# Performance work log

Hardware: AMD Instinct MI355X
Metric: run time of the kernel (lower is better)

Reference implementation:

```python
import functools
import jax, jax.numpy as jnp
from jax import lax
import numpy as np

D_MODEL = 1024
BATCH = 32
SEQ = 256
DEPTH = 2
DEC_BATCH = 2
DEC_SEQ = 1024
PAST_LEN = 256

GRID_W = 64
DH = 64
H_A = 8
KV_A = 2
H_B = 8
H_C = 8
H_D = 8
KV_D = 2
D_MIX_EVEN = (H_A + H_B) * DH
D_MIX_ODD = (H_C + H_D) * DH
D_FF = 2816
ADA_CHUNKS = 9
QBLOCK = 128
MLSTM_CHUNK = 64
NA_KH = 8
NA_KW = 16
NA_SLAB = 2 * NA_KW
SWA_WIN = 128
ROPE_THETA = 10000.0
ROPE_FREQS = DH // 4
ATTN_SCALE = DH ** -0.5
NEG_INF = -1e30
EPS = 1e-6
EVEN_SIZES = (H_A * DH, KV_A * DH, KV_A * DH, H_B * DH, H_B * DH, H_B * DH, 4 * H_B, H_B * DH)
ODD_SIZES = (H_C * DH, H_C * DH, H_C * DH, H_D * DH, KV_D * DH, KV_D * DH)


def rms_norm(x, g):
    xf = x.astype(jnp.float32)
    y = xf * lax.rsqrt(jnp.mean(xf * xf, axis=-1, keepdims=True) + EPS)
    return (y * g.astype(jnp.float32)).astype(x.dtype)


def modulate(h, shift, scale):
    return h * (1 + scale) + shift


def adaln(cond, w, b):
    m = jax.nn.silu(cond) @ w + b
    m = m.reshape(-1, 1, ADA_CHUNKS, D_MODEL)
    return [m[:, :, i] for i in range(ADA_CHUNKS)]


def swiglu(h, w_in, w_out):
    g, u = jnp.split(h @ w_in, 2, axis=-1)
    return (jax.nn.silu(g) * u) @ w_out


def split_cols(p, sizes):
    return jnp.split(p, np.cumsum(sizes)[:-1].tolist(), axis=-1)


def axial_rope(L, dtype):
    t = jnp.arange(L)
    pos = jnp.stack([t // GRID_W, t % GRID_W], axis=-1).astype(jnp.float32)
    freqs = ROPE_THETA ** (-jnp.arange(ROPE_FREQS, dtype=jnp.float32) / ROPE_FREQS)
    ang = (pos[:, :, None] * freqs).reshape(L, 2 * ROPE_FREQS)
    return jnp.cos(ang)[:, None, :].astype(dtype), jnp.sin(ang)[:, None, :].astype(dtype)


def apply_rope(x, cos, sin):
    x1, x2 = jnp.split(x, 2, axis=-1)
    return jnp.concatenate([x1 * cos - x2 * sin, x2 * cos + x1 * sin], axis=-1)


def attend_dense(q, k, v, sink=None):
    B, L, H, dh = q.shape
    KV = k.shape[2]
    G = H // KV
    nb = L // QBLOCK
    qb = q.reshape(B, nb, QBLOCK, KV, G, dh).swapaxes(0, 1)

    def block(qblk):
        s = jnp.einsum('bqkgd,bskd->bkgqs', qblk, k).astype(jnp.float32) * ATTN_SCALE
        if sink is None:
            p = jax.nn.softmax(s, axis=-1)
        else:
            sk = jnp.broadcast_to(sink.astype(jnp.float32).reshape(KV, G, 1, 1), s.shape[:-1] + (1,))
            p = jax.nn.softmax(jnp.concatenate([sk, s], axis=-1), axis=-1)[..., 1:]
        return jnp.einsum('bkgqs,bskd->bqkgd', p.astype(v.dtype), v)

    o = lax.map(block, qb)
    return o.swapaxes(0, 1).reshape(B, L, H * dh)


def swa_latent(q, k, v, k_ctx, v_ctx, sink):
    B, L, H, dh = q.shape
    KV = k.shape[2]
    G = H // KV
    nb = L // QBLOCK
    span = QBLOCK + 2 * SWA_WIN
    pad = ((0, 0), (SWA_WIN, SWA_WIN), (0, 0), (0, 0))
    kidx = jnp.arange(nb)[:, None] * QBLOCK + jnp.arange(span)[None, :]
    kb = jnp.pad(k, pad)[:, kidx]
    vb = jnp.pad(v, pad)[:, kidx]
    qb = q.reshape(B, nb, QBLOCK, KV, G, dh)
    s_loc = jnp.einsum('bnqkgd,bnskd->bnkgqs', qb, kb).astype(jnp.float32) * ATTN_SCALE
    qpos = jnp.arange(L).reshape(nb, QBLOCK)
    kpos = kidx - SWA_WIN
    ok = ((kpos[:, None, :] >= 0) & (kpos[:, None, :] < L)
          & (jnp.abs(kpos[:, None, :] - qpos[:, :, None]) <= SWA_WIN))
    s_loc = jnp.where(ok[None, :, None, None], s_loc, NEG_INF)
    s_ctx = jnp.einsum('bnqkgd,bskd->bnkgqs', qb, k_ctx).astype(jnp.float32) * ATTN_SCALE
    sk = jnp.broadcast_to(sink.astype(jnp.float32).reshape(1, 1, KV, G, 1, 1), s_ctx.shape[:-1] + (1,))
    p = jax.nn.softmax(jnp.concatenate([sk, s_ctx, s_loc], axis=-1), axis=-1).astype(v.dtype)
    P = k_ctx.shape[1]
    o = (jnp.einsum('bnkgqs,bskd->bnqkgd', p[..., 1:1 + P], v_ctx)
         + jnp.einsum('bnkgqs,bnskd->bnqkgd', p[..., 1 + P:], vb))
    return o.reshape(B, L, H * dh)


def na_latent(q, k, v, k_ctx, v_ctx, rpb):
    B, L, H, dh = q.shape
    rows = L // GRID_W
    kh = min(NA_KH, rows)
    ncb = GRID_W // NA_KW
    r = jnp.arange(rows)
    row_idx = jnp.clip(r - kh // 2, 0, rows - kh)[:, None] + jnp.arange(kh)[None, :]
    qcol = jnp.arange(GRID_W).reshape(ncb, NA_KW)
    col_idx = (jnp.clip(jnp.arange(ncb) * NA_KW - NA_KW // 2, 0, GRID_W - NA_SLAB)[:, None]
               + jnp.arange(NA_SLAB)[None, :])
    win_start = jnp.clip(qcol - NA_KW // 2, 0, GRID_W - NA_KW)
    col_ok = ((col_idx[:, None, :] >= win_start[..., None])
              & (col_idx[:, None, :] < win_start[..., None] + NA_KW))
    mask = jnp.broadcast_to(col_ok[:, :, None, :], (ncb, NA_KW, kh, NA_SLAB)).reshape(ncb, NA_KW, kh * NA_SLAB)
    gi = row_idx[:, None, :, None]
    gj = col_idx[None, :, None, :]
    kg = k.reshape(B, rows, GRID_W, H, dh)[:, gi, gj].reshape(B, rows, ncb, kh * NA_SLAB, H, dh)
    vg = v.reshape(B, rows, GRID_W, H, dh)[:, gi, gj].reshape(B, rows, ncb, kh * NA_SLAB, H, dh)
    qg = q.reshape(B, rows, ncb, NA_KW, H, dh)
    s_win = jnp.einsum('brnqhd,brnshd->brnhqs', qg, kg).astype(jnp.float32) * ATTN_SCALE
    dy = row_idx - r[:, None] + (NA_KH - 1)
    dx = jnp.clip(col_idx[:, None, :] - qcol[..., None] + (NA_KW - 1), 0, 2 * NA_KW - 2)
    bias = rpb.astype(jnp.float32)[:, dy[:, None, None, :, None], dx[None, :, :, None, :]]
    bias = bias.transpose(1, 2, 0, 3, 4, 5).reshape(rows, ncb, H, NA_KW, kh * NA_SLAB)
    s_win = jnp.where(mask[None, None, :, None], s_win + bias[None], NEG_INF)
    s_ctx = jnp.einsum('brnqhd,bshd->brnhqs', qg, k_ctx).astype(jnp.float32) * ATTN_SCALE
    p = jax.nn.softmax(jnp.concatenate([s_ctx, s_win], axis=-1), axis=-1).astype(v.dtype)
    P = k_ctx.shape[1]
    o = (jnp.einsum('brnhqs,bshd->brnqhd', p[..., :P], v_ctx)
         + jnp.einsum('brnhqs,brnshd->brnqhd', p[..., P:], vg))
    return o.reshape(B, L, H * dh)


def mlstm_scan(q, k, v, i_pre, f_pre, C0, n0, m0):
    B, L, H, dh = q.shape
    nc = L // MLSTM_CHUNK
    f32 = jnp.float32

    def chunks(a):
        return a.astype(f32).reshape((B, nc, MLSTM_CHUNK) + a.shape[2:]).swapaxes(0, 1)

    xs = (chunks(q), chunks(k) * (dh ** -0.5), chunks(v), chunks(i_pre),
          chunks(jax.nn.log_sigmoid(f_pre.astype(f32))))
    tri = jnp.tril(jnp.ones((MLSTM_CHUNK, MLSTM_CHUNK), dtype=bool))

    def step(carry, xc):
        C, n, m = carry
        qc, kc, vc, li, lf = xc
        li = li.swapaxes(1, 2)
        b = jnp.cumsum(lf.swapaxes(1, 2), axis=-1)
        d = jnp.where(tri, b[..., :, None] - b[..., None, :] + li[..., None, :], -jnp.inf)
        inter = b + m[..., None]
        mt = jnp.maximum(inter, d.max(axis=-1))
        w = jnp.exp(d - mt[..., None]) * jnp.einsum('bthd,bshd->bhts', qc, kc)
        w_inter = jnp.exp(inter - mt)
        num = (jnp.einsum('bhts,bshd->bhtd', w, vc)
               + w_inter[..., None] * jnp.einsum('bthk,bhkv->bhtv', qc, C))
        den = w.sum(axis=-1) + w_inter * jnp.einsum('bthk,bhk->bht', qc, n)
        h = num / jnp.maximum(jnp.abs(den), jnp.exp(-mt))[..., None]
        b_last = b[..., -1]
        dec = b_last[..., None] - b + li
        m_new = jnp.maximum(b_last + m, dec.max(axis=-1))
        ws = jnp.exp(dec - m_new[..., None])
        wc = jnp.exp(b_last + m - m_new)
        C_new = wc[..., None, None] * C + jnp.einsum('bhs,bshk,bshv->bhkv', ws, kc, vc)
        n_new = wc[..., None] * n + jnp.einsum('bhs,bshk->bhk', ws, kc)
        return (C_new, n_new, m_new), h.swapaxes(1, 2)

    (C, n, m), hs = lax.scan(step, (C0.astype(f32), n0.astype(f32), m0.astype(f32)), xs)
    return hs.swapaxes(0, 1).reshape(B, L, H, dh), C, n, m


def mlstm_bidir(qb, kb, vb, gates, ob, head_g, C0, n0, m0):
    B, L = qb.shape[:2]
    flip = lambda a: a[:, ::-1]
    hf, Cf, nf, mf = mlstm_scan(qb, kb, vb, gates[:, :, 0], gates[:, :, 1], C0[:, 0], n0[:, 0], m0[:, 0])
    hb, Cb, nb_, mb = mlstm_scan(flip(qb), flip(kb), flip(vb), flip(gates[:, :, 2]), flip(gates[:, :, 3]),
                                 C0[:, 1], n0[:, 1], m0[:, 1])
    h = (hf + flip(hb)).astype(qb.dtype)
    y = jax.nn.sigmoid(ob) * rms_norm(h, head_g.reshape(H_B, DH)).reshape(B, L, H_B * DH)
    return y, jnp.stack([Cf, Cb], axis=1), jnp.stack([nf, nb_], axis=1), jnp.stack([mf, mb], axis=1)


def even_project(h, w_in, qk_g, gate_b):
    B, L, _ = h.shape
    qa, ka, va, qb, kb, vb, gates, ob = split_cols(h @ w_in, EVEN_SIZES)
    qa = rms_norm(qa.reshape(B, L, H_A, DH), qk_g[0])
    ka = rms_norm(ka.reshape(B, L, KV_A, DH), qk_g[1])
    va = va.reshape(B, L, KV_A, DH)
    heads = lambda a: a.reshape(B, L, H_B, DH)
    gates = (gates + gate_b).reshape(B, L, 4, H_B)
    return qa, ka, va, heads(qb), heads(kb), heads(vb), gates, ob


def even_mixer_context(h, params):
    w_in, w_out, qk_g, gate_b, head_g = params
    B = h.shape[0]
    qa, ka, va, qb, kb, vb, gates, ob = even_project(h, w_in, qk_g, gate_b)
    ya = attend_dense(qa, ka, va)
    C0 = jnp.zeros((B, 2, H_B, DH, DH), jnp.float32)
    n0 = jnp.zeros((B, 2, H_B, DH), jnp.float32)
    m0 = jnp.zeros((B, 2, H_B), jnp.float32)
    yb, C, n, m = mlstm_bidir(qb, kb, vb, gates, ob, head_g, C0, n0, m0)
    return jnp.concatenate([ya, yb], axis=-1) @ w_out, (ka, va, C, n, m)


def even_mixer_latent(h, params, cache):
    w_in, w_out, qk_g, gate_b, head_g = params
    k_ctx, v_ctx, C0, n0, m0 = cache
    L = h.shape[1]
    qa, ka, va, qb, kb, vb, gates, ob = even_project(h, w_in, qk_g, gate_b)
    cos, sin = axial_rope(L, qa.dtype)
    qa, ka = apply_rope(qa, cos, sin), apply_rope(ka, cos, sin)
    ya = attend_dense(qa, jnp.concatenate([k_ctx.astype(ka.dtype), ka], axis=1),
                      jnp.concatenate([v_ctx.astype(va.dtype), va], axis=1))
    yb = mlstm_bidir(qb, kb, vb, gates, ob, head_g, C0, n0, m0)[0]
    return jnp.concatenate([ya, yb], axis=-1) @ w_out, ()

# ... rest of the reference not shown
```

## Files before the change

### kernel.hip

```cpp
#include <hip/hip_runtime.h>
#include <hip/hip_cooperative_groups.h>
#include <cstdio>
namespace cg = cooperative_groups;

#ifndef REP_MASK
#define REP_MASK 0
#endif
#ifndef SINGLE_LAUNCH
#define SINGLE_LAUNCH 1
#endif

typedef unsigned short u16;
typedef __attribute__((ext_vector_type(8))) short bf16x8;
typedef __attribute__((ext_vector_type(4))) float f32x4;
typedef __attribute__((ext_vector_type(4))) unsigned u32x4;
#define LAS __attribute__((address_space(3)))

constexpr int D = 1024, NCTX = 8192, MTOK = 10240;
constexpr int DFF = 2816, NFF = 5632;
constexpr int P0N = 2848, P0P = 3072, P1N = 2304;
constexpr int PSTR = 2944;
constexpr float EPS = 1e-6f;

enum { I_XP = 0, I_XS, I_C0K, I_C0V, I_SC, I_SN, I_SM, I_NAK, I_NAV, I_SWK, I_SWV, I_C, I_CCTX, I_NF,
// ... 268 lines not shown
    const float4* g = (const float4*)(p->in[I_L0 + L_NORM]);
    for (int row = blockIdx.x * 8 + w; row < MTOK; row += gridDim.x * 8) {
      const float4* src = (row < NCTX) ? (const float4*)(p->in[I_XP] + (size_t)row * D) : (const float4*)(p->in[I_XS] + (size_t)(row - NCTX) * D);
      float4* xr = (float4*)(x + (size_t)row * D);
      const float4* sc = (const float4*)(mod + (size_t)cond_of(row) * 9216 + 1024);
      float ss = 0.f;
#pragma unroll
      for (int i = 0; i < 4; ++i) {
        int q = lane + i * 64;
        float4 v = src[q];
        ss += v.x * v.x + v.y * v.y + v.z * v.z + v.w * v.w;
        xr[q] = v;
        float4 gg = g[q], s2 = sc[q];
        uint2 o = make_uint2(pack2(v.x * (gg.x * (1.f + s2.x)), v.y * (gg.y * (1.f + s2.y))), pack2(v.z * (gg.z * (1.f + s2.z)), v.w * (gg.w * (1.f + s2.w))));
        *(uint2*)(xn + (size_t)row * D + q * 4) = o;
      }
      ss = wave_sum(ss);
      if (lane == 0) rowss[row] = ss;
    }
  }
}

__device__ __forceinline__ void final_phase(CP p) {
  const int tid = get_tid(), lane = tid & 63, w = tid >> 6;
  float* x = p->out + O_X;
  const float* rowss = (const float*)(p->ws + OFF_ROWSS) + 6 * MTOK;
  const float4* g = (const float4*)p->in[I_NF];
  for (int row = blockIdx.x * 8 + w; row < MTOK; row += gridDim.x * 8) {
    float4* xr = (float4*)(x + (size_t)row * D);
    const float rstd = rsqrtf(rowss[row] * (1.f / 1024.f) + EPS);
#pragma unroll
    for (int i = 0; i < 4; ++i) {
      int q = lane + i * 64;
      float4 v = xr[q], gg = g[q];
      xr[q] = make_float4(v.x * rstd * gg.x, v.y * rstd * gg.y, v.z * rstd * gg.z, v.w * rstd * gg.w);
    }
  }
}

enum { EPI_SWIGLU = 0, EPI_RESID = 1, EPI_MIX0 = 2, EPI_MIX1 = 3 };
constexpr int BM = 256, BK = 64, HALF = 128, HT = HALF * BK, NXCD = 8, WGM = 8;

__device__ __forceinline__ int lds_byte(int r, int c) {
  int st = (r >> 4) * 2 + (c >> 5), rr = r & 15, cc = c & 31, ob = rr * 64 + cc * 2;
  return st * 1024 + (ob ^ (((ob >> 9) & 1) << 5));
}
__device__ __forceinline__ void stage_rc(int b, int& R, int& C) {
  int st = b / 1024, sb = b % 1024, swz = sb ^ (((sb >> 9) & 1) << 5);
  R = (st >> 1) * 16 + swz / 64; C = (st & 1) * 32 + (swz % 64) / 2;
}

template <int EPI>
__device__ __forceinline__ void gemm256_tile(CP p, const u16* A, const u16* Bt, const int K,
                                             const int brow, const int bcol, int l, int gchunk, float coef, int nid, u16* shm, const int tid) {
#define SWZ_LANE() ([]() { unsigned ln = __builtin_amdgcn_mbcnt_hi(~0u, __builtin_amdgcn_mbcnt_lo(~0u, 0u)); asm volatile("" : "+v"(ln)); \
    unsigned ob = (ln & 15u) * 64u + (ln >> 4) * 16u; return ob ^ (((ob >> 9) & 1u) << 5); }())
#define SAI(b, h) ((b) * 2 + (h))
#define SBI(b, h) (4 + (b) * 2 + (h))
#define STAGE(PI, BASE, br, kt) do { \
    const char* _gb = (const char*)(BASE) + ((long)(br) * K + (long)(kt) * BK) * 2; \
    char* _lp = (char*)shm + (PI) * (HT * 2) + wave_lds; \
    __builtin_amdgcn_global_load_lds((const unsigned*)(_gb + voff0), (LAS unsigned*)(_lp), 16, 0, 0); \
    __builtin_amdgcn_global_load_lds((const unsigned*)(_gb + (long)K * 128 + voff0), (LAS unsigned*)(_lp + 8192), 16, 0, 0); } while (0)
#define LDA(dst, PI) do { unsigned _o = SWZ_LANE() + a_uni; asm volatile("" : "+v"(_o)); _o &= 0x23F0u; \
    _Pragma("unroll") for (int m = 0; m < 4; ++m) _Pragma("unroll") for (int k = 0; k < 2; ++k) \
      dst[m][k] = *reinterpret_cast<const bf16x8*>((const char*)shm + (PI) * (HT * 2) + m * 2048 + k * 1024 + _o); } while (0)
#define LDB(dst, PI) do { unsigned _o = SWZ_LANE() + b_uni; asm volatile("" : "+v"(_o)); _o &= 0x33F0u; \
    _Pragma("unroll") for (int n = 0; n < 2; ++n) _Pragma("unroll") for (int k = 0; k < 2; ++k) \
      dst[n][k] = *reinterpret_cast<const bf16x8*>((const char*)shm + (PI) * (HT * 2) + n * 2048 + k * 1024 + _o); } while (0)
#define MMA(ai, bj, At_, Bt_) do { __builtin_amdgcn_s_setprio(1); \
    _Pragma("unroll") for (int m = 0; m < 4; ++m) _Pragma("unroll") for (int n = 0; n < 2; ++n) _Pragma("unroll") for (int k = 0; k < 2; ++k) \
      acc[ai][bj][m][n] = __builtin_amdgcn_mfma_f32_16x16x32_bf16(At_[m][k], Bt_[n][k], acc[ai][bj][m][n], 0, 0, 0); \
    __builtin_amdgcn_s_setprio(0); } while (0)
#define WAIT_V(n) asm volatile("s_waitcnt vmcnt(" #n ")" ::: "memory")
#define WAIT_L(n) asm volatile("s_waitcnt lgkmcnt(" #n ")" ::: "memory")
#define BAR __builtin_amdgcn_s_barrier()
#define SCHED __builtin_amdgcn_sched_barrier(0)
  const int wid = __builtin_amdgcn_readfirstlane(tid >> 6), lane = tid & 63, wr = wid >> 2, wc = wid & 3, fr = lane & 15, fq = lane >> 4;
  const int wave_lds = (wid & 7) * 1024;
  unsigned voff0;
  { int r_, c_; stage_rc(tid * 16, r_, c_); voff0 = (unsigned)(r_ * K + c_) * 2u; }
  const unsigned a_uni = (unsigned)(wr * 8192), b_uni = (unsigned)(wc * 4096);
  f32x4 acc[2][2][4][2];
#pragma unroll
  for (int a = 0; a < 2; ++a)
#pragma unroll
    for (int b = 0; b < 2; ++b)
#pragma unroll
      for (int m = 0; m < 4; ++m)
#pragma unroll
        for (int n = 0; n < 2; ++n) acc[a][b][m][n] = (f32x4){0.f, 0.f, 0.f, 0.f};
  bf16x8 At[4][2], B0[2][2], B1[2][2];
  const int nt = K / BK;
  WAIT_V(0);
  __syncthreads();
  STAGE(SBI(0, 0), Bt, bcol, 0); STAGE(SAI(0, 0), A, brow, 0);
  STAGE(SBI(0, 1), Bt, bcol + HALF, 0); STAGE(SAI(0, 1), A, brow + HALF, 0);
  if (wr == 1) BAR;
  WAIT_V(4); BAR;
  STAGE(SBI(1, 0), Bt, bcol, 1); STAGE(SAI(1, 0), A, brow, 1); STAGE(SBI(1, 1), Bt, bcol + HALF, 1);
  WAIT_V(6); BAR;
  for (int t = 0; t < nt - 2; t += 2) {
    LDB(B0, SBI(0, 0)); SCHED; LDA(At, SAI(0, 0)); STAGE(SAI(1, 1), A, brow + HALF, t + 1);
    WAIT_L(8); BAR; WAIT_L(0); MMA(0, 0, At, B0); BAR; SCHED;
    LDB(B1, SBI(0, 1)); STAGE(SBI(0, 0), Bt, bcol, t + 2);
    BAR; WAIT_L(0); MMA(0, 1, At, B1); BAR;
    LDA(At, SAI(0, 1)); STAGE(SAI(0, 0), A, brow, t + 2);
    BAR; WAIT_L(0); MMA(1, 0, At, B0); BAR; SCHED;
    STAGE(SBI(0, 1), Bt, bcol + HALF, t + 2);
    WAIT_V(6); BAR; MMA(1, 1, At, B1); BAR;
    LDB(B0, SBI(1, 0)); SCHED; LDA(At, SAI(1, 0)); STAGE(SAI(0, 1), A, brow + HALF, t + 2);
    WAIT_L(8); BAR; WAIT_L(0); MMA(0, 0, At, B0); BAR; SCHED;
    LDB(B1, SBI(1, 1)); STAGE(SBI(1, 0), Bt, bcol, t + 3);
    BAR; WAIT_L(0); MMA(0, 1, At, B1); BAR;
    LDA(At, SAI(1, 1)); STAGE(SAI(1, 0), A, brow, t + 3);
    BAR; WAIT_L(0); MMA(1, 0, At, B0); BAR; SCHED;
    STAGE(SBI(1, 1), Bt, bcol + HALF, t + 3);
    WAIT_V(6); BAR; MMA(1, 1, At, B1); BAR;
  }
  { LDB(B0, SBI(0, 0)); LDA(At, SAI(0, 0)); STAGE(SAI(1, 1), A, brow + HALF, nt - 1);
    BAR; WAIT_L(0); MMA(0, 0, At, B0); BAR;
    LDB(B1, SBI(0, 1)); BAR; WAIT_L(0); MMA(0, 1, At, B1); BAR;
    LDA(At, SAI(0, 1)); WAIT_V(4); BAR; WAIT_L(0); MMA(1, 0, At, B0); MMA(1, 1, At, B1); BAR; }
  { LDB(B0, SBI(1, 0)); LDA(At, SAI(1, 0)); WAIT_V(2); BAR; WAIT_L(0); MMA(0, 0, At, B0); BAR;
    LDB(B1, SBI(1, 1)); WAIT_V(0); BAR; WAIT_L(0); MMA(0, 1, At, B1); BAR;
    LDA(At, SAI(1, 1)); BAR; WAIT_L(0); MMA(1, 0, At, B0); MMA(1, 1, At, B1); BAR; }
  if (wr == 0) BAR;
#undef SAI
#undef SWZ_LANE
#undef SBI
#undef STAGE
#undef LDA
#undef LDB
#undef MMA
#undef WAIT_V
#undef WAIT_L
#undef BAR
#undef SCHED
  if (EPI == EPI_SWIGLU) {
    u16* H = (u16*)(p->ws + OFF_HP);
    const int hcl = wc * 32 + fr;
    const int hc0 = (bcol >> 1) + hcl;
    const float* rowss = (const float*)(p->ws + OFF_ROWSS) + (size_t)nid * MTOK;
    const float* bias = (const float*)(p->ws + OFF_BIAS) + (size_t)(nid * 3 + cond_of(brow)) * NFF;
    float bg[2], bu[2];
#pragma unroll
    for (int n = 0; n < 2; ++n) { bg[n] = bias[hc0 + n * 16]; bu[n] = bias[DFF + hc0 + n * 16]; }
    u16* Hs = shm;
#pragma unroll
    for (int ai = 0; ai < 2; ++ai)
#pragma unroll
      for (int m = 0; m < 4; ++m)
#pragma unroll
        for (int j = 0; j < 4; ++j) {
          const int rl = ai * 128 + wr * 64 + m * 16 + fq * 4 + j;
          const float rstd = rsqrtf(rowss[brow + rl] * (1.f / 1024.f) + EPS);
#pragma unroll
          for (int n = 0; n < 2; ++n) {
            float g = acc[ai][0][m][n][j] * rstd + bg[n], u = acc[ai][1][m][n][j] * rstd + bu[n];
            float h = g / (1.f + __expf(-g)) * u;
            Hs[rl * 136 + hcl + n * 16] = f2bf(h);
          }
        }
    __syncthreads();
#pragma unroll
    for (int i = 0; i < 8; ++i) {
      const int q = tid + 512 * i, r = q >> 4, c = q & 15;
      const u32x4 v = *(const u32x4*)(Hs + r * 136 + c * 8);
      *(u32x4*)(H + (size_t)(brow + r) * DFF + (bcol >> 1) + c * 8) = v;
    }
  } else if (EPI == EPI_RESID) {
    float* x = p->out + O_X;
    const float* mod = (const float*)(p->ws + OFF_MOD);
    u16* xn = (u16*)(p->ws + OFF_XN);
    float* rowss = (float*)(p->ws + OFF_ROWSS) + (size_t)nid * MTOK;
    const int cnd = cond_of(brow);
    const bool has_next = nid < 6;
    const int ln = (nid % 6) / 3, wn = nid % 3;
    const int col4 = bcol + lane * 4;
    float4 gt4 = *(const float4*)(mod + (l * 3 + cnd) * 9216 + gchunk * 1024 + col4);
    gt4.x *= coef; gt4.y *= coef; gt4.z *= coef; gt4.w *= coef;
    float4 gs4 = make_float4(0.f, 0.f, 0.f, 0.f);
    if (has_next) {
      const float4 ng = *(const float4*)(p->in[(ln ? I_L1 : I_L0) + L_NORM] + wn * 1024 + col4);
      const float4 sc = *(const float4*)(mod + (ln * 3 + cnd) * 9216 + (3 * wn + 1) * 1024 + col4);
      gs4 = make_float4(ng.x * (1.f + sc.x), ng.y * (1.f + sc.y), ng.z * (1.f + sc.z), ng.w * (1.f + sc.w));
    }
    float* Cs = (float*)shm;
    float4 xv0[16], xv1[16];
#pragma unroll
    for (int i = 0; i < 16; ++i) xv0[i] = *(const float4*)(x + (size_t)(brow + wid + 8 * i) * D + col4);
// ... 329 lines not shown
        }
      }
    } else if (lt >= 0 && d.mode == 2) {
      const int off = d.a0 + lt * 64 - half * 64;
#pragma unroll
      for (int j = 0; j < 4; ++j)
#pragma unroll
        for (int n = 0; n < 4; ++n) {
          int dd = off + (n * 16 + fr) - ((w & 3) * 16 + fq * 4 + j);
          bool ok = (dd <= 128) && (dd >= -128);
          sv[j][n] = ok ? sv[j][n] : -1e30f;
        }
    }
#pragma unroll
    for (int j = 0; j < 4; ++j) {
      float mx = fmaxf(fmaxf(sv[j][0], sv[j][1]), fmaxf(sv[j][2], sv[j][3]));
      mx = grp16_max(mx);
      float mn = fmaxf(m_i[j], mx);
      float alpha = __expf(m_i[j] - mn);
      float rs = 0.f;
#pragma unroll
      for (int n = 0; n < 4; ++n) {
        float pj = __expf(sv[j][n] - mn);
        rs += pj;
        Ps[(fq * 4 + j) * AS_ + n * 16 + fr] = f2bf(pj);
      }
      l_i[j] = l_i[j] * alpha + rs;
      m_i[j] = mn;
#pragma unroll
      for (int n = 0; n < 4; ++n) o[n][j] *= alpha;
    }
    __builtin_amdgcn_wave_barrier();
#pragma unroll
    for (int ks = 0; ks < 2; ++ks) {
      bf16x8 pa = *(const bf16x8*)(Ps + fr * AS_ + ks * 32 + fq * 8);
#pragma unroll
      for (int n = 0; n < 4; ++n) {
        bf16x8 vb = *(const bf16x8*)(Vt + (n * 16 + fr) * AS_ + ks * 32 + fq * 8);
        o[n] = __builtin_amdgcn_mfma_f32_16x16x32_bf16(pa, vb, o[n], 0, 0, 0);
      }
    }
    __builtin_amdgcn_wave_barrier();
  }
  u16* ymix = (u16*)(p->ws + OFF_YMIX);
#pragma unroll
  for (int j = 0; j < 4; ++j) {
    float inv = 1.f / grp16_sum(l_i[j]);
    u16* yp = ymix + (size_t)(d.qrow0 + w * 16 + fq * 4 + j) * D + d.ocol + fr;
#pragma unroll
    for (int n = 0; n < 4; ++n) yp[n * 16] = f2bf(o[n][j] * inv);
  }
}

__device__ __forceinline__ int st_slot(int isctx, int b, int dir, int head, int cc) {
  int ch = (b * 2 + dir) * 8 + head;
  return isctx ? (ch * 4 + cc) : (2048 + ch * 16 + cc);
}

__device__ __forceinline__ void mlstm_state_item(CP p, int isctx, int b, int head, float* sm) {
  const int tid = get_tid(), dir = tid >> 8, t = tid & 255, ty = t >> 4, tx = t & 15, lane = t & 63;
  const u16* proj = (const u16*)(p->ws + OFF_HP);
  const float* gates = (const float*)(p->ws + OFF_GATES);
  float* stC = (float*)(p->ws + OFF_STC);
  float* stn = (float*)(p->ws + OFF_STN);
  float* stm = (float*)(p->ws + OFF_STM);
  float* Ks = sm + (dir * 2) * TILE_F; float* Vs = sm + (dir * 2 + 1) * TILE_F;
  float* sws = sm + 8 * TILE_F + dir * 256;
  float* sn = sws + 64;
  float* ssc = sn + 64;
  const int nc = isctx ? 4 : 16, L = isctx ? 256 : 1024;
  const int seq0 = isctx ? b * 256 : NCTX + b * 1024;
  float c[4][4];
  float m;
  __syncthreads();
  if (isctx) {
#pragma unroll
    for (int i = 0; i < 4; ++i)
#pragma unroll
      for (int j = 0; j < 4; ++j) c[i][j] = 0.f;
    if (t < 64) sn[t] = 0.f;
    m = 0.f;
  } else {
    int ch = (b * 2 + dir) * 8 + head;
    const float* C0 = p->in[I_SC] + (size_t)ch * 4096;
#pragma unroll
    for (int i = 0; i < 4; ++i) {
      float4 v = *(const float4*)(C0 + (ty * 4 + i) * 64 + tx * 4);
      c[i][0] = v.x; c[i][1] = v.y; c[i][2] = v.z; c[i][3] = v.w;
    }
    if (t < 64) sn[t] = p->in[I_SN][ch * 64 + t];
    m = p->in[I_SM][ch];
  }
  uint4 ka, kb, va, vb;
  float g_li = 0.f, g_fp = 0.f;
  auto prefetch = [&](int cc) {
    const int tok0 = dir ? (L - 1 - cc * 64) : cc * 64;
    const long rs = dir ? -(long)PSTR : (long)PSTR;
    const u16* base = proj + (size_t)(seq0 + tok0) * PSTR;
    tile_ld_regs(base + 1280 + head * 64, rs, t, ka, kb);
    tile_ld_regs(base + 1792 + head * 64, rs, t, va, vb);
    if (t < 64) {
      int tr = seq0 + (dir ? tok0 - lane : tok0 + lane);
      g_li = gates[(size_t)tr * 32 + (dir * 2) * 8 + head];
      g_fp = gates[(size_t)tr * 32 + (dir * 2 + 1) * 8 + head];
    }
  };
  prefetch(0);
  for (int cc = 0; cc < nc; ++cc) {
    __syncthreads();
    const int slot = st_slot(isctx, b, dir, head, cc);
#pragma unroll
    for (int i = 0; i < 4; ++i)
      *(float4*)(stC + (size_t)slot * 4096 + (ty * 4 + i) * 64 + tx * 4) = make_float4(c[i][0], c[i][1], c[i][2], c[i][3]);
    if (t < 64) stn[slot * 64 + t] = sn[t];
    if (t == 0) stm[slot] = m;
    tile_st_regs(Ks, t, ka, kb, 0.125f);
    tile_st_regs(Vs, t, va, vb, 1.f);
    if (t < 64) {
      float li = g_li, fp = g_fp;
      float lf = logsigmoidf_(fp);
      float bb = wave_scan_add(lf, lane);
      float a = li - bb;
      float amax = wave_max(a);
      float blast = __shfl(bb, 63);
      float mnew = blast + fmaxf(m, amax);
      sws[lane] = expf(blast + a - mnew);
      if (lane == 0) { ssc[0] = expf(blast + m - mnew); ssc[1] = mnew; }
    }
    if (cc + 1 < nc) prefetch(cc + 1);
    __syncthreads();
    const float wc = ssc[0];
    m = ssc[1];
#pragma unroll
    for (int i = 0; i < 4; ++i)
#pragma unroll
      for (int j = 0; j < 4; ++j) c[i][j] *= wc;
    float nacc = 0.f;
    {
      f32x2 ca[4], cb[4];
#pragma unroll
      for (int i = 0; i < 4; ++i) { ca[i] = (f32x2){c[i][0], c[i][1]}; cb[i] = (f32x2){c[i][2], c[i][3]}; }
#pragma unroll 4
      for (int s = 0; s < 64; ++s) {
        const float w = sws[s];
        const f32x4 kk = *(const f32x4*)(Ks + s * TS + ty * 4);
        const f32x4 vv = *(const f32x4*)(Vs + s * TS + tx * 4);
#pragma unroll
        for (int i = 0; i < 4; ++i) {
          const float kw = kk[i] * w;
          const f32x2 k2 = (f32x2){kw, kw};
          ca[i] += k2 * vv.xy;
          cb[i] += k2 * vv.zw;
        }
        if (t < 64) nacc += w * Ks[s * TS + t];
      }
#pragma unroll
      for (int i = 0; i < 4; ++i) { c[i][0] = ca[i].x; c[i][1] = ca[i].y; c[i][2] = cb[i].x; c[i][3] = cb[i].y; }
    }
    if (t < 64) sn[t] = wc * sn[t] + nacc;
  }
  __syncthreads();
  if (isctx) {
    int ch = (b * 2 + dir) * 8 + head;
    float* Co = p->out + O_C + (size_t)ch * 4096;
#pragma unroll
    for (int i = 0; i < 4; ++i)
      *(float4*)(Co + (ty * 4 + i) * 64 + tx * 4) = make_float4(c[i][0], c[i][1], c[i][2], c[i][3]);
    if (t < 64) p->out[O_N + ch * 64 + t] = sn[t];
    if (t == 0) p->out[O_M + ch] = m;
  }
}

__device__ __forceinline__ void mlstm_out_item(CP p, int isctx, int b, int head, int c, float* sm) {
  const int tid = get_tid(), dir = tid >> 8, t = tid & 255, ty = t >> 4, tx = t & 15, lane = t & 63;
  const u16* proj = (const u16*)(p->ws + OFF_HP);
  const float* gates = (const float*)(p->ws + OFF_GATES);
  const float* stC = (const float*)(p->ws + OFF_STC);
  const float* stn = (const float*)(p->ws + OFF_STN);
  const float* stm = (const float*)(p->ws + OFF_STM);
  float* Qs = sm + (dir * 4) * TILE_F; float* KCs = Qs + TILE_F; float* Vs = Qs + 2 * TILE_F; float* Ws = Qs + 3 * TILE_F;
  float* Ws1 = sm + 7 * TILE_F;
  float* sa = sm + 8 * TILE_F + dir * 256;
  float* sM = sa + 64;
  float* sb = sM + 64;
  float* sn = sb + 64;
  const int nc = isctx ? 4 : 16;
  const int mb = (isctx ? b * 256 : NCTX + b * 1024) + c * 64;
  const int cc = dir ? nc - 1 - c : c;
  const int slot = st_slot(isctx, b, dir, head, cc);
  const float m0 = stm[slot];
  __syncthreads();
  const long rs = dir ? -(long)PSTR : (long)PSTR;
  const u16* base = proj + (size_t)(mb + (dir ? 63 : 0)) * PSTR;
  load_tile_bf16(Qs, base + 768 + head * 64, rs, 1.f, t);
  load_tile_bf16(KCs, base + 1280 + head * 64, rs, 0.125f, t);
  load_tile_bf16(Vs, base + 1792 + head * 64, rs, 1.f, t);
  if (t < 64) {
    int tr = mb + (dir ? 63 - lane : lane);
    float li = gates[(size_t)tr * 32 + (dir * 2) * 8 + head];
    float fp = gates[(size_t)tr * 32 + (dir * 2 + 1) * 8 + head];
    float lf = logsigmoidf_(fp);
    float bb = wave_scan_add(lf, lane);
    float a = li - bb;
    float pm = wave_scan_max(a, lane);
    sa[lane] = a; sM[lane] = fmaxf(m0, pm); sb[lane] = bb;
    sn[lane] = stn[slot * 64 + lane];
  }
  __syncthreads();
  float hd[4][4];
  {
    float s[4][4];
    qk_micro(Qs, KCs, ty, tx, s);
    float rsum[4];
#pragma unroll
    for (int i = 0; i < 4; ++i) {
      int tq = ty * 4 + i;
      float Mt = sM[tq];
      float r = 0.f;
#pragma unroll
      for (int j = 0; j < 4; ++j) {
        int sidx = tx + 16 * j;
        float w = (sidx <= tq) ? expf(sa[sidx] - Mt) * s[i][j] : 0.f;
        Ws[tq * TS + sidx] = w;
        r += w;
      }
      rsum[i] = grp16_sum(r);
    }
    __syncthreads();
    load_tile_f32(KCs, stC + (size_t)slot * 4096, 64, t);
    __syncthreads();
    float num[4][4], qc[4][4];
#pragma unroll
    for (int i = 0; i < 4; ++i)
#pragma unroll
      for (int j = 0; j < 4; ++j) { num[i][j] = 0.f; qc[i][j] = 0.f; }
    pv_micro(Ws, Vs, ty, tx, num);
    pv_micro(Qs, KCs, ty, tx, qc);
#pragma unroll
    for (int i = 0; i < 4; ++i) {
      int tq = ty * 4 + i;
      float4 q4 = *(const float4*)(Qs + tq * TS + tx * 4);
      float4 n4 = *(const float4*)(sn + tx * 4);
      float qn = q4.x * n4.x + q4.y * n4.y + q4.z * n4.z + q4.w * n4.w;
      qn = grp16_sum(qn);
      float Mt = sM[tq];
      float wi = expf(m0 - Mt);
      float den = rsum[i] + wi * qn;
      float mt = sb[tq] + Mt;
      float dn = fmaxf(fabsf(den), expf(-mt));
      float inv = 1.f / dn;
#pragma unroll
      for (int j = 0; j < 4; ++j) hd[i][j] = (num[i][j] + wi * qc[i][j]) * inv;
    }
  }
  __syncthreads();
  if (dir == 1) {
#pragma unroll
    for (int i = 0; i < 4; ++i)
      *(float4*)(Ws1 + (63 - (ty * 4 + i)) * TS + tx * 4) = make_float4(hd[i][0], hd[i][1], hd[i][2], hd[i][3]);
  }
  __syncthreads();
  if (dir == 0) {
    const float* hg = p->in[I_L0 + L_X2] + head * 64 + tx * 4;
    u16* ymix = (u16*)(p->ws + OFF_YMIX);
#pragma unroll
    for (int i = 0; i < 4; ++i) {
      float4 v = *(const float4*)(Ws1 + (ty * 4 + i) * TS + tx * 4);
      float h0 = hd[i][0] + v.x, h1 = hd[i][1] + v.y, h2 = hd[i][2] + v.z, h3 = hd[i][3] + v.w;
      float ss = h0 * h0 + h1 * h1 + h2 * h2 + h3 * h3;
      ss = grp16_sum(ss);
      float rstd = rsqrtf(ss * (1.f / 64.f) + EPS);
      int tr = mb + ty * 4 + i;
      uint2 ob = *(const uint2*)(proj + (size_t)tr * PSTR + 2336 + head * 64 + tx * 4);
      float y0 = sigmoidf_(bflo(ob.x)) * (h0 * rstd * hg[0]);
      float y1 = sigmoidf_(bfhi(ob.x)) * (h1 * rstd * hg[1]);
      float y2 = sigmoidf_(bflo(ob.y)) * (h2 * rstd * hg[2]);
      float y3 = sigmoidf_(bfhi(ob.y)) * (h3 * rstd * hg[3]);
      *(uint2*)(ymix + (size_t)tr * D + 512 + head * 64 + tx * 4) = make_uint2(pack2(y0, y1), pack2(y2, y3));
    }
  }
}

__device__ __forceinline__ int next_item(int* ctr, int* s_item) {
  __syncthreads();
  if (get_tid() == 0) *s_item = atomicAdd(ctr, 1);
  __syncthreads();
  return *s_item;
}

__device__ __forceinline__ void mix0_phase_a(CP p, float* sm, int* s_item, int coff) {
  int* ctr = (int*)(p->ws + OFF_CTR) + 0 + coff;
  for (;;) {
    int it = next_item(ctr, s_item);
    if (it >= 912) break;
    if (it >= 128 && it < 144) {
      int v = it - 128; int b = v >> 3, head = v & 7;
      mlstm_state_item(p, 0, b, head, sm);
    } else if (it >= 656) {
      int v = it - 656; int b = v >> 3, head = v & 7;
      mlstm_state_item(p, 1, b, head, sm);
    } else {
      AttnDesc d;
      d.mode = 0; d.a0 = 0; d.r0 = 0; d.rpb = nullptr; d.sink = 0.f; d.has_sink = 0;
      if (it < 128) {
        int b = it >> 6, h = (it >> 3) & 7, qb = it & 7;
        d.qrow0 = NCTX + b * 1024 + qb * 128; d.qcol = h * 64; d.ocol = h * 64;
        d.ck = p->in[I_C0K] + (size_t)b * 256 * 128 + (h >> 2) * 64; d.cv = p->in[I_C0V] + (size_t)b * 256 * 128 + (h >> 2) * 64;
        d.cstride = 128; d.nctx = 4;
        d.krow0 = NCTX + b * 1024; d.nloc = 16; d.kcol = 512 + (h >> 2) * 64; d.vcol = 640 + (h >> 2) * 64;
      } else {
        int v = it - 144; int b = v >> 4, h = (v >> 1) & 7, qb = v & 1;
        d.qrow0 = b * 256 + qb * 128; d.qcol = h * 64; d.ocol = h * 64;
        d.ck = nullptr; d.cv = nullptr; d.cstride = 0; d.nctx = 0;
        d.krow0 = b * 256; d.nloc = 4; d.kcol = 512 + (h >> 2) * 64; d.vcol = 640 + (h >> 2) * 64;
      }
      attn_item(p, d, sm);
    }
  }
}

__device__ __forceinline__ void mix0_phase_b(CP p, float* sm, int* s_item, int coff) {
  int* ctr = (int*)(p->ws + OFF_CTR) + 1 + coff;
  for (;;) {
    int it = next_item(ctr, s_item);
    if (it >= 1280) break;
    if (it < 256) {
      int b = it >> 7, head = (it >> 4) & 7, c = it & 15;
      mlstm_out_item(p, 0, b, head, c, sm);
    } else {
      int v = it - 256; int b = v >> 5, head = (v >> 2) & 7, c = v & 3;
      mlstm_out_item(p, 1, b, head, c, sm);
// ... 199 lines not shown
```

Measured before the change: 1.684 ms.

## Move mLSTM state and chunk-output math onto bf16 MFMA with bf16 transposed state slots

Rewrites the mLSTM state-scan and chunk-output items so their inner products (K^T V state update, normalizer, Q K^T, W V, Q C, Q n) run as 16x16x32 bf16 MFMA instead of scalar fp32 FMA loops. Per-chunk state snapshots are now stored transposed in bf16, with the normalizer packed as an extra row, instead of fp32 C and n arrays. This cuts state-workspace traffic and LDS footprint. Gate scans are computed per wave in registers, which removes some shared-memory round trips and barriers. The trade-off is bf16 rounding of the intermediate chunk states and weights, which could affect accuracy.

```diff
diff --git a/kernel.hip b/kernel.hip
--- a/kernel.hip
+++ b/kernel.hip
@@ -344,7 +344,7 @@
 
 template <int EPI>
 __device__ __forceinline__ void gemm256_tile(CP p, const u16* A, const u16* Bt, const int K,
-                                             const int brow, const int bcol, int l, int gchunk, float coef, int nid, u16* shm, const int tid) {
+                                             const int brow, const int bcol, int l, int gchunk, float coef, int nid, u16* shm, const int tid0) {
 #define SWZ_LANE() ([]() { unsigned ln = __builtin_amdgcn_mbcnt_hi(~0u, __builtin_amdgcn_mbcnt_lo(~0u, 0u)); asm volatile("" : "+v"(ln)); \
     unsigned ob = (ln & 15u) * 64u + (ln >> 4) * 16u; return ob ^ (((ob >> 9) & 1u) << 5); }())
 #define SAI(b, h) ((b) * 2 + (h))
@@ -368,10 +368,10 @@
 #define WAIT_L(n) asm volatile("s_waitcnt lgkmcnt(" #n ")" ::: "memory")
 #define BAR __builtin_amdgcn_s_barrier()
 #define SCHED __builtin_amdgcn_sched_barrier(0)
-  const int wid = __builtin_amdgcn_readfirstlane(tid >> 6), lane = tid & 63, wr = wid >> 2, wc = wid & 3, fr = lane & 15, fq = lane >> 4;
+  const int wid = __builtin_amdgcn_readfirstlane(tid0 >> 6), wr = wid >> 2, wc = wid & 3;
   const int wave_lds = (wid & 7) * 1024;
   unsigned voff0;
-  { int r_, c_; stage_rc(tid * 16, r_, c_); voff0 = (unsigned)(r_ * K + c_) * 2u; }
+  { int r_, c_; stage_rc(tid0 * 16, r_, c_); voff0 = (unsigned)(r_ * K + c_) * 2u; }
   const unsigned a_uni = (unsigned)(wr * 8192), b_uni = (unsigned)(wc * 4096);
   f32x4 acc[2][2][4][2];
 #pragma unroll
@@ -429,6 +429,9 @@
 #undef WAIT_L
 #undef BAR
 #undef SCHED
+  unsigned lane_e = __builtin_amdgcn_mbcnt_hi(~0u, __builtin_amdgcn_mbcnt_lo(~0u, 0u));
+  asm volatile("" : "+v"(lane_e));
+  const int lane = (int)lane_e, fr = lane & 15, fq = lane >> 4, tid = wid * 64 + lane;
   if (EPI == EPI_SWIGLU) {
     u16* H = (u16*)(p->ws + OFF_HP);
     const int hcl = wc * 32 + fr;
@@ -864,231 +867,258 @@
   }
 }
 
+constexpr int ST_SLOT = 65 * 64;
 __device__ __forceinline__ int st_slot(int isctx, int b, int dir, int head, int cc) {
   int ch = (b * 2 + dir) * 8 + head;
   return isctx ? (ch * 4 + cc) : (2048 + ch * 16 + cc);
 }
+__device__ __forceinline__ void unpack16(const uint4& a, const uint4& b, float v[16]) {
+  v[0] = bflo(a.x); v[1] = bfhi(a.x); v[2] = bflo(a.y); v[3] = bfhi(a.y); v[4] = bflo(a.z); v[5] = bfhi(a.z); v[6] = bflo(a.w); v[7] = bfhi(a.w);
+  v[8] = bflo(b.x); v[9] = bfhi(b.x); v[10] = bflo(b.y); v[11] = bfhi(b.y); v[12] = bflo(b.z); v[13] = bfhi(b.z); v[14] = bflo(b.w); v[15] = bfhi(b.w);
+}
+__device__ __forceinline__ void store_t16(u16* dstT, int s, const uint4& a, const uint4& b) {
+  dstT[0 * 72 + s] = (u16)(a.x & 0xffff); dstT[1 * 72 + s] = (u16)(a.x >> 16); dstT[2 * 72 + s] = (u16)(a.y & 0xffff); dstT[3 * 72 + s] = (u16)(a.y >> 16);
+  dstT[4 * 72 + s] = (u16)(a.z & 0xffff); dstT[5 * 72 + s] = (u16)(a.z >> 16); dstT[6 * 72 + s] = (u16)(a.w & 0xffff); dstT[7 * 72 + s] = (u16)(a.w >> 16);
+  dstT[8 * 72 + s] = (u16)(b.x & 0xffff); dstT[9 * 72 + s] = (u16)(b.x >> 16); dstT[10 * 72 + s] = (u16)(b.y & 0xffff); dstT[11 * 72 + s] = (u16)(b.y >> 16);
+  dstT[12 * 72 + s] = (u16)(b.z & 0xffff); dstT[13 * 72 + s] = (u16)(b.z >> 16); dstT[14 * 72 + s] = (u16)(b.w & 0xffff); dstT[15 * 72 + s] = (u16)(b.w >> 16);
+}
 
 __device__ __forceinline__ void mlstm_state_item(CP p, int isctx, int b, int head, float* sm) {
-  const int tid = get_tid(), dir = tid >> 8, t = tid & 255, ty = t >> 4, tx = t & 15, lane = t & 63;
+  const int tid = get_tid(), dir = tid >> 8, t = tid & 255, w4 = t >> 6, lane = t & 63, fr = lane & 15, fq = lane >> 4;
   const u16* proj = (const u16*)(p->ws + OFF_HP);
   const float* gates = (const float*)(p->ws + OFF_GATES);
-  float* stC = (float*)(p->ws + OFF_STC);
-  float* stn = (float*)(p->ws + OFF_STN);
+  u16* stCt = (u16*)(p->ws + OFF_STC);
   float* stm = (float*)(p->ws + OFF_STM);
-  float* Ks = sm + (dir * 2) * TILE_F; float* Vs = sm + (dir * 2 + 1) * TILE_F;
-  float* sws = sm + 8 * TILE_F + dir * 256;
-  float* sn = sws + 64;
-  float* ssc = sn + 64;
+  u16* KtW = (u16*)sm + dir * (2 * 64 * 72);
+  u16* Vt = KtW + 64 * 72;
   const int nc = isctx ? 4 : 16, L = isctx ? 256 : 1024;
   const int seq0 = isctx ? b * 256 : NCTX + b * 1024;
-  float c[4][4];
+  const int ch = (b * 2 + dir) * 8 + head;
+  f32x4 cacc[4], nacc;
   float m;
-  __syncthreads();
   if (isctx) {
 #pragma unroll
-    for (int i = 0; i < 4; ++i)
-#pragma unroll
-      for (int j = 0; j < 4; ++j) c[i][j] = 0.f;
-    if (t < 64) sn[t] = 0.f;
+    for (int nt = 0; nt < 4; ++nt) cacc[nt] = (f32x4){0.f, 0.f, 0.f, 0.f};
+    nacc = (f32x4){0.f, 0.f, 0.f, 0.f};
     m = 0.f;
   } else {
-    int ch = (b * 2 + dir) * 8 + head;
     const float* C0 = p->in[I_SC] + (size_t)ch * 4096;
 #pragma unroll
-    for (int i = 0; i < 4; ++i) {
-      float4 v = *(const float4*)(C0 + (ty * 4 + i) * 64 + tx * 4);
-      c[i][0] = v.x; c[i][1] = v.y; c[i][2] = v.z; c[i][3] = v.w;
-    }
-    if (t < 64) sn[t] = p->in[I_SN][ch * 64 + t];
+    for (int nt = 0; nt < 4; ++nt)
+#pragma unroll
+      for (int j = 0; j < 4; ++j) cacc[nt][j] = C0[(w4 * 16 + fq * 4 + j) * 64 + nt * 16 + fr];
+#pragma unroll
+    for (int j = 0; j < 4; ++j) nacc[j] = p->in[I_SN][ch * 64 + w4 * 16 + fq * 4 + j];
     m = p->in[I_SM][ch];
   }
+  const bf16x8 ones = (bf16x8){0x3F80, 0x3F80, 0x3F80, 0x3F80, 0x3F80, 0x3F80, 0x3F80, 0x3F80};
+  const int srow = t >> 2, part = t & 3;
   uint4 ka, kb, va, vb;
-  float g_li = 0.f, g_fp = 0.f;
+  float g_li, g_fp;
   auto prefetch = [&](int cc) {
     const int tok0 = dir ? (L - 1 - cc * 64) : cc * 64;
     const long rs = dir ? -(long)PSTR : (long)PSTR;
     const u16* base = proj + (size_t)(seq0 + tok0) * PSTR;
     tile_ld_regs(base + 1280 + head * 64, rs, t, ka, kb);
     tile_ld_regs(base + 1792 + head * 64, rs, t, va, vb);
-    if (t < 64) {
-      int tr = seq0 + (dir ? tok0 - lane : tok0 + lane);
-      g_li = gates[(size_t)tr * 32 + (dir * 2) * 8 + head];
-      g_fp = gates[(size_t)tr * 32 + (dir * 2 + 1) * 8 + head];
-    }
+    const int tr = seq0 + (dir ? tok0 - lane : tok0 + lane);
+    g_li = gates[(size_t)tr * 32 + (dir * 2) * 8 + head];
+    g_fp = gates[(size_t)tr * 32 + (dir * 2 + 1) * 8 + head];
   };
   prefetch(0);
   for (int cc = 0; cc < nc; ++cc) {
+    const int slot = st_slot(isctx, b, dir, head, cc);
+#pragma unroll
+    for (int nt = 0; nt < 4; ++nt)
+      *(uint2*)(stCt + (size_t)slot * ST_SLOT + (nt * 16 + fr) * 64 + w4 * 16 + fq * 4) = make_uint2(pack2(cacc[nt][0], cacc[nt][1]), pack2(cacc[nt][2], cacc[nt][3]));
+    if (fr == 0) *(uint2*)(stCt + (size_t)slot * ST_SLOT + 64 * 64 + w4 * 16 + fq * 4) = make_uint2(pack2(nacc[0], nacc[1]), pack2(nacc[2], nacc[3]));
+    if (t == 0) stm[slot] = m;
+    const float lf = logsigmoidf_(g_fp);
+    const float bb = wave_scan_add(lf, lane);
+    const float a = g_li - bb;
+    const float amax = wave_max(a);
+    const float blast = __shfl(bb, 63);
+    const float mnew = blast + fmaxf(m, amax);
+    const float wsv = expf(blast + a - mnew);
+    const float wc = expf(blast + m - mnew);
+    const float ws_row = __shfl(wsv, (w4 * 16 + (lane >> 2))) * 0.125f;
     __syncthreads();
-    const int slot = st_slot(isctx, b, dir, head, cc);
-#pragma unroll
-    for (int i = 0; i < 4; ++i)
-      *(float4*)(stC + (size_t)slot * 4096 + (ty * 4 + i) * 64 + tx * 4) = make_float4(c[i][0], c[i][1], c[i][2], c[i][3]);
-    if (t < 64) stn[slot * 64 + t] = sn[t];
-    if (t == 0) stm[slot] = m;
-    tile_st_regs(Ks, t, ka, kb, 0.125f);
-    tile_st_regs(Vs, t, va, vb, 1.f);
-    if (t < 64) {
-      float li = g_li, fp = g_fp;
-      float lf = logsigmoidf_(fp);
-      float bb = wave_scan_add(lf, lane);
-      float a = li - bb;
-      float amax = wave_max(a);
-      float blast = __shfl(bb, 63);
-      float mnew = blast + fmaxf(m, amax);
-      sws[lane] = expf(blast + a - mnew);
-      if (lane == 0) { ssc[0] = expf(blast + m - mnew); ssc[1] = mnew; }
-    }
+    {
+      float kv[16];
+      unpack16(ka, kb, kv);
+      u16* dk = KtW + (part * 16) * 72 + srow;
+#pragma unroll
+      for (int e = 0; e < 16; ++e) dk[e * 72] = f2bf(kv[e] * ws_row);
+      store_t16(Vt + (part * 16) * 72, srow, va, vb);
+    }
+    __syncthreads();
     if (cc + 1 < nc) prefetch(cc + 1);
-    __syncthreads();
-    const float wc = ssc[0];
-    m = ssc[1];
-#pragma unroll
-    for (int i = 0; i < 4; ++i)
-#pragma unroll
-      for (int j = 0; j < 4; ++j) c[i][j] *= wc;
-    float nacc = 0.f;
-    {
-      f32x2 ca[4], cb[4];
-#pragma unroll
-      for (int i = 0; i < 4; ++i) { ca[i] = (f32x2){c[i][0], c[i][1]}; cb[i] = (f32x2){c[i][2], c[i][3]}; }
-#pragma unroll 4
-      for (int s = 0; s < 64; ++s) {
-        const float w = sws[s];
-        const f32x4 kk = *(const f32x4*)(Ks + s * TS + ty * 4);
-        const f32x4 vv = *(const f32x4*)(Vs + s * TS + tx * 4);
-#pragma unroll
-        for (int i = 0; i < 4; ++i) {
-          const float kw = kk[i] * w;
-          const f32x2 k2 = (f32x2){kw, kw};
-          ca[i] += k2 * vv.xy;
-          cb[i] += k2 * vv.zw;
-        }
-        if (t < 64) nacc += w * Ks[s * TS + t];
+#pragma unroll
+    for (int nt = 0; nt < 4; ++nt) { cacc[nt][0] *= wc; cacc[nt][1] *= wc; cacc[nt][2] *= wc; cacc[nt][3] *= wc; }
+    nacc[0] *= wc; nacc[1] *= wc; nacc[2] *= wc; nacc[3] *= wc;
+#pragma unroll
+    for (int ks = 0; ks < 2; ++ks) {
+      const bf16x8 af = *(const bf16x8*)(KtW + (w4 * 16 + fr) * 72 + ks * 32 + fq * 8);
+#pragma unroll
+      for (int nt = 0; nt < 4; ++nt) {
+        const bf16x8 bfv = *(const bf16x8*)(Vt + (nt * 16 + fr) * 72 + ks * 32 + fq * 8);
+        cacc[nt] = __builtin_amdgcn_mfma_f32_16x16x32_bf16(af, bfv, cacc[nt], 0, 0, 0);
       }
-#pragma unroll
-      for (int i = 0; i < 4; ++i) { c[i][0] = ca[i].x; c[i][1] = ca[i].y; c[i][2] = cb[i].x; c[i][3] = cb[i].y; }
-    }
-    if (t < 64) sn[t] = wc * sn[t] + nacc;
+      nacc = __builtin_amdgcn_mfma_f32_16x16x32_bf16(af, ones, nacc, 0, 0, 0);
+    }
+    m = mnew;
   }
   __syncthreads();
   if (isctx) {
-    int ch = (b * 2 + dir) * 8 + head;
     float* Co = p->out + O_C + (size_t)ch * 4096;
 #pragma unroll
-    for (int i = 0; i < 4; ++i)
-      *(float4*)(Co + (ty * 4 + i) * 64 + tx * 4) = make_float4(c[i][0], c[i][1], c[i][2], c[i][3]);
-    if (t < 64) p->out[O_N + ch * 64 + t] = sn[t];
+    for (int nt = 0; nt < 4; ++nt)
+#pragma unroll
+      for (int j = 0; j < 4; ++j) Co[(w4 * 16 + fq * 4 + j) * 64 + nt * 16 + fr] = cacc[nt][j];
+    if (fr == 0) {
+#pragma unroll
+      for (int j = 0; j < 4; ++j) p->out[O_N + ch * 64 + w4 * 16 + fq * 4 + j] = nacc[j];
+    }
     if (t == 0) p->out[O_M + ch] = m;
   }
 }
 
 __device__ __forceinline__ void mlstm_out_item(CP p, int isctx, int b, int head, int c, float* sm) {
-  const int tid = get_tid(), dir = tid >> 8, t = tid & 255, ty = t >> 4, tx = t & 15, lane = t & 63;
+  const int tid = get_tid(), dir = tid >> 8, t = tid & 255, w4 = t >> 6, lane = t & 63, fr = lane & 15, fq = lane >> 4;
   const u16* proj = (const u16*)(p->ws + OFF_HP);
   const float* gates = (const float*)(p->ws + OFF_GATES);
-  const float* stC = (const float*)(p->ws + OFF_STC);
-  const float* stn = (const float*)(p->ws + OFF_STN);
+  const u16* stCt = (const u16*)(p->ws + OFF_STC);
   const float* stm = (const float*)(p->ws + OFF_STM);
-  float* Qs = sm + (dir * 4) * TILE_F; float* KCs = Qs + TILE_F; float* Vs = Qs + 2 * TILE_F; float* Ws = Qs + 3 * TILE_F;
-  float* Ws1 = sm + 7 * TILE_F;
-  float* sa = sm + 8 * TILE_F + dir * 256;
-  float* sM = sa + 64;
-  float* sb = sM + 64;
-  float* sn = sb + 64;
+  constexpr int HALF16 = 64 * 72 * 2 + 80 * 72 + 4 * 16 * 72;
+  u16* Ks = (u16*)sm + dir * HALF16;
+  u16* Vt = Ks + 64 * 72;
+  u16* Cts = Vt + 64 * 72;
+  u16* Ws = Cts + 80 * 72 + w4 * (16 * 72);
+  float* Hs = (float*)((u16*)sm + 2 * HALF16);
   const int nc = isctx ? 4 : 16;
   const int mb = (isctx ? b * 256 : NCTX + b * 1024) + c * 64;
   const int cc = dir ? nc - 1 - c : c;
   const int slot = st_slot(isctx, b, dir, head, cc);
   const float m0 = stm[slot];
-  __syncthreads();
-  const long rs = dir ? -(long)PSTR : (long)PSTR;
-  const u16* base = proj + (size_t)(mb + (dir ? 63 : 0)) * PSTR;
-  load_tile_bf16(Qs, base + 768 + head * 64, rs, 1.f, t);
-  load_tile_bf16(KCs, base + 1280 + head * 64, rs, 0.125f, t);
-  load_tile_bf16(Vs, base + 1792 + head * 64, rs, 1.f, t);
-  if (t < 64) {
-    int tr = mb + (dir ? 63 - lane : lane);
-    float li = gates[(size_t)tr * 32 + (dir * 2) * 8 + head];
-    float fp = gates[(size_t)tr * 32 + (dir * 2 + 1) * 8 + head];
-    float lf = logsigmoidf_(fp);
-    float bb = wave_scan_add(lf, lane);
-    float a = li - bb;
-    float pm = wave_scan_max(a, lane);
-    sa[lane] = a; sM[lane] = fmaxf(m0, pm); sb[lane] = bb;
-    sn[lane] = stn[slot * 64 + lane];
-  }
-  __syncthreads();
-  float hd[4][4];
+  const int srow = t >> 2, part = t & 3;
+  uint4 ka, kb, va, vb;
   {
-    float s[4][4];
-    qk_micro(Qs, KCs, ty, tx, s);
-    float rsum[4];
-#pragma unroll
-    for (int i = 0; i < 4; ++i) {
-      int tq = ty * 4 + i;
-      float Mt = sM[tq];
-      float r = 0.f;
-#pragma unroll
-      for (int j = 0; j < 4; ++j) {
-        int sidx = tx + 16 * j;
-        float w = (sidx <= tq) ? expf(sa[sidx] - Mt) * s[i][j] : 0.f;
-        Ws[tq * TS + sidx] = w;
-        r += w;
+    const long rs = dir ? -(long)PSTR : (long)PSTR;
+    const u16* base = proj + (size_t)(mb + (dir ? 63 : 0)) * PSTR;
+    tile_ld_regs(base + 1280 + head * 64, rs, t, ka, kb);
+    tile_ld_regs(base + 1792 + head * 64, rs, t, va, vb);
+  }
+  u32x4 c0v, c1v, c2v;
+  {
+    const u16* cs = stCt + (size_t)slot * ST_SLOT;
+    c0v = *(const u32x4*)(cs + t * 8);
+    c1v = *(const u32x4*)(cs + (t + 256) * 8);
+    c2v = (t < 8) ? *(const u32x4*)(cs + (t + 512) * 8) : (u32x4){0u, 0u, 0u, 0u};
+  }
+  bf16x8 qf[2];
+  {
+    const int tq = w4 * 16 + fr;
+    const u16* qp = proj + (size_t)(mb + (dir ? 63 - tq : tq)) * PSTR + 768 + head * 64 + fq * 8;
+    qf[0] = *(const bf16x8*)(qp);
+    qf[1] = *(const bf16x8*)(qp + 32);
+  }
+  float a, M, bb;
+  {
+    const int tr = mb + (dir ? 63 - lane : lane);
+    const float li = gates[(size_t)tr * 32 + (dir * 2) * 8 + head];
+    const float fp = gates[(size_t)tr * 32 + (dir * 2 + 1) * 8 + head];
+    const float lf = logsigmoidf_(fp);
+    bb = wave_scan_add(lf, lane);
+    a = li - bb;
+    M = fmaxf(m0, wave_scan_max(a, lane));
+  }
+  __syncthreads();
+  *(uint4*)(Ks + srow * 72 + part * 16) = ka;
+  *(uint4*)(Ks + srow * 72 + part * 16 + 8) = kb;
+  store_t16(Vt + (part * 16) * 72, srow, va, vb);
+  *(u32x4*)(Cts + (t >> 3) * 72 + (t & 7) * 8) = c0v;
+  *(u32x4*)(Cts + ((t + 256) >> 3) * 72 + (t & 7) * 8) = c1v;
+  if (t < 8) *(u32x4*)(Cts + 64 * 72 + t * 8) = c2v;
+  __syncthreads();
+  f32x4 sacc[4];
+#pragma unroll
+  for (int nt = 0; nt < 4; ++nt) sacc[nt] = (f32x4){0.f, 0.f, 0.f, 0.f};
+#pragma unroll
+  for (int ks = 0; ks < 2; ++ks)
+#pragma unroll
+    for (int nt = 0; nt < 4; ++nt) {
+      const bf16x8 kf = *(const bf16x8*)(Ks + (nt * 16 + fr) * 72 + ks * 32 + fq * 8);
+      sacc[nt] = __builtin_amdgcn_mfma_f32_16x16x32_bf16(qf[ks], kf, sacc[nt], 0, 0, 0);
+    }
+  float a_s[4], M_t[4], b_t[4], rs[4];
+#pragma unroll
+  for (int nt = 0; nt < 4; ++nt) a_s[nt] = __shfl(a, nt * 16 + fr);
+#pragma unroll
+  for (int j = 0; j < 4; ++j) { M_t[j] = __shfl(M, w4 * 16 + fq * 4 + j); b_t[j] = __shfl(bb, w4 * 16 + fq * 4 + j); rs[j] = 0.f; }
+#pragma unroll
+  for (int j = 0; j < 4; ++j) {
+    const int tt = w4 * 16 + fq * 4 + j;
+#pragma unroll
+    for (int nt = 0; nt < 4; ++nt) {
+      const int ss = nt * 16 + fr;
+      const float w = (ss <= tt) ? expf(a_s[nt] - M_t[j]) * (sacc[nt][j] * 0.125f) : 0.f;
+      rs[j] += w;
+      Ws[(fq * 4 + j) * 72 + ss] = f2bf(w);
+    }
+  }
+  __builtin_amdgcn_wave_barrier();
+  f32x4 num[4], qc[4], qn;
+#pragma unroll
+  for (int nt = 0; nt < 4; ++nt) { num[nt] = (f32x4){0.f, 0.f, 0.f, 0.f}; qc[nt] = (f32x4){0.f, 0.f, 0.f, 0.f}; }
+  qn = (f32x4){0.f, 0.f, 0.f, 0.f};
+#pragma unroll
+  for (int ks = 0; ks < 2; ++ks) {
+    const bf16x8 wa = *(const bf16x8*)(Ws + fr * 72 + ks * 32 + fq * 8);
+#pragma unroll
+    for (int nt = 0; nt < 4; ++nt) {
+      const bf16x8 vb8 = *(const bf16x8*)(Vt + (nt * 16 + fr) * 72 + ks * 32 + fq * 8);
+      num[nt] = __builtin_amdgcn_mfma_f32_16x16x32_bf16(wa, vb8, num[nt], 0, 0, 0);
+      const bf16x8 cb8 = *(const bf16x8*)(Cts + (nt * 16 + fr) * 72 + ks * 32 + fq * 8);
+      qc[nt] = __builtin_amdgcn_mfma_f32_16x16x32_bf16(qf[ks], cb8, qc[nt], 0, 0, 0);
+    }
+    const bf16x8 nb8 = *(const bf16x8*)(Cts + 64 * 72 + ks * 32 + fq * 8);
+    qn = __builtin_amdgcn_mfma_f32_16x16x32_bf16(qf[ks], nb8, qn, 0, 0, 0);
+  }
+  float hv[4][4];
+#pragma unroll
+  for (int j = 0; j < 4; ++j) {
+    const float wi = expf(m0 - M_t[j]);
+    const float den = grp16_sum(rs[j]) + wi * qn[j];
+    const float mt = b_t[j] + M_t[j];
+    const float inv = 1.f / fmaxf(fabsf(den), expf(-mt));
+#pragma unroll
+    for (int nt = 0; nt < 4; ++nt) hv[j][nt] = (num[nt][j] + wi * qc[nt][j]) * inv;
+  }
+  if (dir == 1) {
+#pragma unroll
+    for (int j = 0; j < 4; ++j)
+#pragma unroll
+      for (int nt = 0; nt < 4; ++nt) Hs[(63 - (w4 * 16 + fq * 4 + j)) * 68 + nt * 16 + fr] = hv[j][nt];
+  }
+  __syncthreads();
+  if (dir == 0) {
+    const float* hg = p->in[I_L0 + L_X2] + head * 64;
+    u16* ymix = (u16*)(p->ws + OFF_YMIX);
+#pragma unroll
+    for (int j = 0; j < 4; ++j) {
+      const int tt = w4 * 16 + fq * 4 + j;
+      float h[4], ss = 0.f;
+#pragma unroll
+      for (int nt = 0; nt < 4; ++nt) { h[nt] = hv[j][nt] + Hs[tt * 68 + nt * 16 + fr]; ss += h[nt] * h[nt]; }
+      ss = grp16_sum(ss);
+      const float rstd = rsqrtf(ss * (1.f / 64.f) + EPS);
+      const int tr = mb + tt;
+#pragma unroll
+      for (int nt = 0; nt < 4; ++nt) {
+        const int v = nt * 16 + fr;
+        const float ob = bflo((unsigned)proj[(size_t)tr * PSTR + 2336 + head * 64 + v]);
+        ymix[(size_t)tr * D + 512 + head * 64 + v] = f2bf(sigmoidf_(ob) * (h[nt] * rstd * hg[v]));
       }
-      rsum[i] = grp16_sum(r);
-    }
-    __syncthreads();
-    load_tile_f32(KCs, stC + (size_t)slot * 4096, 64, t);
-    __syncthreads();
-    float num[4][4], qc[4][4];
-#pragma unroll
-    for (int i = 0; i < 4; ++i)
-#pragma unroll
-      for (int j = 0; j < 4; ++j) { num[i][j] = 0.f; qc[i][j] = 0.f; }
-    pv_micro(Ws, Vs, ty, tx, num);
-    pv_micro(Qs, KCs, ty, tx, qc);
-#pragma unroll
-    for (int i = 0; i < 4; ++i) {
-      int tq = ty * 4 + i;
-      float4 q4 = *(const float4*)(Qs + tq * TS + tx * 4);
-      float4 n4 = *(const float4*)(sn + tx * 4);
-      float qn = q4.x * n4.x + q4.y * n4.y + q4.z * n4.z + q4.w * n4.w;
-      qn = grp16_sum(qn);
-      float Mt = sM[tq];
-      float wi = expf(m0 - Mt);
-      float den = rsum[i] + wi * qn;
-      float mt = sb[tq] + Mt;
-      float dn = fmaxf(fabsf(den), expf(-mt));
-      float inv = 1.f / dn;
-#pragma unroll
-      for (int j = 0; j < 4; ++j) hd[i][j] = (num[i][j] + wi * qc[i][j]) * inv;
-    }
-  }
-  __syncthreads();
-  if (dir == 1) {
-#pragma unroll
-    for (int i = 0; i < 4; ++i)
-      *(float4*)(Ws1 + (63 - (ty * 4 + i)) * TS + tx * 4) = make_float4(hd[i][0], hd[i][1], hd[i][2], hd[i][3]);
-  }
-  __syncthreads();
-  if (dir == 0) {
-    const float* hg = p->in[I_L0 + L_X2] + head * 64 + tx * 4;
-    u16* ymix = (u16*)(p->ws + OFF_YMIX);
-#pragma unroll
-    for (int i = 0; i < 4; ++i) {
-      float4 v = *(const float4*)(Ws1 + (ty * 4 + i) * TS + tx * 4);
-      float h0 = hd[i][0] + v.x, h1 = hd[i][1] + v.y, h2 = hd[i][2] + v.z, h3 = hd[i][3] + v.w;
-      float ss = h0 * h0 + h1 * h1 + h2 * h2 + h3 * h3;
-      ss = grp16_sum(ss);
-      float rstd = rsqrtf(ss * (1.f / 64.f) + EPS);
-      int tr = mb + ty * 4 + i;
-      uint2 ob = *(const uint2*)(proj + (size_t)tr * PSTR + 2336 + head * 64 + tx * 4);
-      float y0 = sigmoidf_(bflo(ob.x)) * (h0 * rstd * hg[0]);
-      float y1 = sigmoidf_(bfhi(ob.x)) * (h1 * rstd * hg[1]);
-      float y2 = sigmoidf_(bflo(ob.y)) * (h2 * rstd * hg[2]);
-      float y3 = sigmoidf_(bfhi(ob.y)) * (h3 * rstd * hg[3]);
-      *(uint2*)(ymix + (size_t)tr * D + 512 + head * 64 + tx * 4) = make_uint2(pack2(y0, y1), pack2(y2, y3));
     }
   }
 }
```

Measured after the change: 1.576 ms. -6.4%, faster.
